# Performance work log

Hardware: AMD Instinct MI355X
Metric: run time of the kernel (lower is better)

## Reference

```python
"""Hybrid decoder block: parallel RWKV-7 time mixing and S5 complex-diagonal SSM branches merged by learned per-channel sigmoid gates, followed by a causal depthwise-conv gated MLP, with sandwich RMSNorm and 16 Hymba-style meta tokens.

Inputs: x (BATCH, SEQ, D_MODEL) float32 plus learned parameters (per-layer parameters carry a leading DEPTH axis).
Output: (BATCH, SEQ, D_MODEL); the meta-token positions are dropped.
"""
import math
import jax, jax.numpy as jnp
from jax import lax

D_MODEL = 1024
BATCH = 4
SEQ = 8192
DEPTH = 1

N_META = 16
RWKV_WIDTH = D_MODEL // 2
HEAD_DIM = 64
RWKV_HEADS = RWKV_WIDTH // HEAD_DIM
W_LORA = 64
A_LORA = 64
G_LORA = 128
RWKV_PROJ = 3 * RWKV_WIDTH + W_LORA + A_LORA + G_LORA
RWKV_SPLITS = [RWKV_WIDTH, 2 * RWKV_WIDTH, 3 * RWKV_WIDTH, 3 * RWKV_WIDTH + W_LORA, 3 * RWKV_WIDTH + W_LORA + A_LORA]
GN_EPS = 64e-5
S5_WIDTH = D_MODEL // 2
S5_GROUP = 16
S5_GROUPS = S5_WIDTH // S5_GROUP
S5_STATE = 64
N_BRANCH = 2
PROJ_WIDTH = RWKV_PROJ + S5_WIDTH + N_BRANCH * D_MODEL
D_FF = 2816
CONV_W = 3
RMS_EPS = 1e-6


def _rms_norm(x, g):
    xf = x.astype(jnp.float32)
    y = xf * lax.rsqrt(jnp.mean(xf * xf, axis=-1, keepdims=True) + RMS_EPS)
    return (y * g.astype(jnp.float32)).astype(x.dtype)


def _token_shift(p):
    return jnp.pad(p, ((0, 0), (1, 0), (0, 0)))[:, :-1, :]


def _rwkv7_step(S, inp):
    r_t, w_t, k_t, v_t, kk_t, b_t = inp
    sa = jnp.einsum('bhvk,bhk->bhv', S, -kk_t)
    S = S * w_t[:, :, None, :] + sa[..., None] * b_t[:, :, None, :] + v_t[..., None] * k_t[:, :, None, :]
    y = jnp.einsum('bhvk,bhk->bhv', S, r_t)
    return S, y


def _rwkv7_branch(p, mu, w0, w_up, a0, a_up, g_up, k_k, k_a, r_k, ln_g, ln_b, w_branch):
    f32 = jnp.float32
    bsz, t_len, _ = p.shape
    p = p + (_token_shift(p) - p) * mu
    r, k, v, wd, ad, gd = jnp.split(p, RWKV_SPLITS, axis=-1)
    w_log = -jax.nn.softplus(-(w0 + jnp.tanh(wd) @ w_up)) - 0.5
    decay = jnp.exp(-jnp.exp(w_log.astype(f32)))
    a = jax.nn.sigmoid(a0 + ad @ a_up)
    g = jax.nn.sigmoid(gd) @ g_up

    def heads(t):
        return t.astype(f32).reshape(bsz, t_len, RWKV_HEADS, HEAD_DIM)

    kk = heads(k * k_k)
    kk = kk / jnp.maximum(jnp.linalg.norm(kk, axis=-1, keepdims=True), 1e-12)
    k = k * (1 + (a - 1) * k_a)
    r_h, k_h, v_h, w_h, a_h = heads(r), heads(k), heads(v), heads(decay), heads(a)

    def tm(t):
        return jnp.moveaxis(t, 1, 0)

    s0 = jnp.zeros((bsz, RWKV_HEADS, HEAD_DIM, HEAD_DIM), f32)
    _, y = lax.scan(_rwkv7_step, s0, (tm(r_h), tm(w_h), tm(k_h), tm(v_h), tm(kk), tm(kk * a_h)))
    y = jnp.moveaxis(y, 0, 1)
    mean = jnp.mean(y, axis=-1, keepdims=True)
    var = jnp.mean(jnp.square(y - mean), axis=-1, keepdims=True)
    y = ((y - mean) * lax.rsqrt(var + GN_EPS)).reshape(bsz, t_len, RWKV_WIDTH)
    y = y * ln_g.astype(f32) + ln_b.astype(f32)
    bonus = jnp.sum(r_h * k_h * r_k.astype(f32), axis=-1, keepdims=True) * v_h
    y = (y + bonus.reshape(bsz, t_len, RWKV_WIDTH)) * g.astype(f32)
    return y.astype(p.dtype) @ w_branch


def _ssm_combine(e1, e2):
    a1, b1 = e1
    a2, b2 = e2
    return a1 * a2, a2 * b1 + b2


def _s5_branch(u, lam_re, lam_im, log_dt, b_re, b_im, c_re, c_im, d, w_glu):
    f32 = jnp.float32
    bsz, t_len, _ = u.shape
    ut = jnp.moveaxis(u.astype(f32).reshape(bsz, t_len, S5_GROUPS, S5_GROUP), 1, 0)
    lam = lax.complex(jnp.minimum(lam_re.astype(f32), -1e-4), lam_im.astype(f32))
    dt = jnp.exp(log_dt.astype(f32))[:, None]
    lam_bar = jnp.exp(lam * dt)
    b_bar = ((lam_bar - 1) / lam)[..., None] * lax.complex(b_re.astype(f32), b_im.astype(f32))
    bu = jnp.einsum('tbgh,gnh->tbgn', ut.astype(jnp.complex64), b_bar)
    a_el = jnp.broadcast_to(lam_bar, (t_len, 1) + lam_bar.shape)
    _, xs = lax.associative_scan(_ssm_combine, (a_el, bu), axis=0)
    c = lax.complex(c_re.astype(f32), c_im.astype(f32))
    y = jnp.einsum('tbgn,ghn->tbgh', xs, c).real + d.astype(f32).reshape(S5_GROUPS, S5_GROUP) * ut
    y = jnp.moveaxis(y, 0, 1).reshape(bsz, t_len, S5_WIDTH)
    y = jax.nn.gelu(y).astype(u.dtype)
    z = y @ w_glu
    return z[..., :D_MODEL] * jax.nn.sigmoid(z[..., D_MODEL:])


def _causal_dwconv(a, w, b):
    c = w.shape[-1]
    y = lax.conv_general_dilated(a, w[:, None, :].astype(a.dtype), window_strides=(1,),
                                 padding=[(CONV_W - 1, 0)], dimension_numbers=('NWC', 'WIO', 'NWC'),
                                 feature_group_count=c)
    return y + b


def setup_inputs(seed: int = 0) -> dict:
    key = jax.random.key(seed)
    ks = iter(jax.random.split(key, 40))
    L = DEPTH

    def nrm(shape, scale):
        return jax.random.normal(next(ks), shape, jnp.float32) * scale

    def unif(shape, lo, hi):
        return jax.random.uniform(next(ks), shape, jnp.float32, lo, hi)

    lam_im0 = jnp.broadcast_to(math.pi * jnp.arange(S5_STATE, dtype=jnp.float32), (L, S5_GROUPS, S5_STATE))
    return {
        "x": nrm((BATCH, SEQ, D_MODEL), 1.0),
        "meta_tokens": nrm((N_META, D_MODEL), 1.0),
        "norm_mix_pre": 1.0 + nrm((L, D_MODEL), 0.02),
        "norm_mix_post": 1.0 + nrm((L, D_MODEL), 0.02),
        "w_in": nrm((L, D_MODEL, PROJ_WIDTH), D_MODEL ** -0.5),
        "rwkv_shift_mu": unif((L, RWKV_PROJ), 0.0, 1.0),
        "rwkv_w0": unif((L, RWKV_WIDTH), -6.0, 1.0),
        "rwkv_w_up": nrm((L, W_LORA, RWKV_WIDTH), 0.1),
        "rwkv_a0": nrm((L, RWKV_WIDTH), 0.1),
        "rwkv_a_up": nrm((L, A_LORA, RWKV_WIDTH), 0.1),
        "rwkv_g_up": nrm((L, G_LORA, RWKV_WIDTH), G_LORA ** -0.5),
        "rwkv_k_k": 0.85 + nrm((L, RWKV_WIDTH), 0.02),
        "rwkv_k_a": 1.0 + nrm((L, RWKV_WIDTH), 0.02),
        "rwkv_r_k": nrm((L, RWKV_HEADS, HEAD_DIM), 0.1),
        "rwkv_ln_gain": 1.0 + nrm((L, RWKV_WIDTH), 0.02),
        "rwkv_ln_bias": nrm((L, RWKV_WIDTH), 0.02),
        "rwkv_w_branch": nrm((L, RWKV_WIDTH, D_MODEL), RWKV_WIDTH ** -0.5),
        "s5_lambda_re": -0.5 + nrm((L, S5_GROUPS, S5_STATE), 0.01),
        "s5_lambda_im": lam_im0 + nrm((L, S5_GROUPS, S5_STATE), 0.01),
        "s5_log_dt": unif((L, S5_GROUPS), math.log(1e-3), math.log(1e-1)),
        "s5_b_re": nrm((L, S5_GROUPS, S5_STATE, S5_GROUP), (2 * S5_GROUP) ** -0.5),
        "s5_b_im": nrm((L, S5_GROUPS, S5_STATE, S5_GROUP), (2 * S5_GROUP) ** -0.5),
        "s5_c_re": nrm((L, S5_GROUPS, S5_GROUP, S5_STATE), (2 * S5_STATE) ** -0.5),
        "s5_c_im": nrm((L, S5_GROUPS, S5_GROUP, S5_STATE), (2 * S5_STATE) ** -0.5),
        "s5_d": nrm((L, S5_WIDTH), 1.0),
        "s5_w_glu": nrm((L, S5_WIDTH, 2 * D_MODEL), S5_WIDTH ** -0.5),
        "w_out": nrm((L, D_MODEL, D_MODEL), D_MODEL ** -0.5),
        "norm_ffn_pre": 1.0 + nrm((L, D_MODEL), 0.02),
        "norm_ffn_post": 1.0 + nrm((L, D_MODEL), 0.02),
        "ffn_w_up": nrm((L, D_MODEL, 2 * D_FF), D_MODEL ** -0.5),
        "ffn_conv_w": nrm((L, CONV_W, D_FF), CONV_W ** -0.5),
        "ffn_conv_b": nrm((L, D_FF), 0.02),
        "ffn_w_down": nrm((L, D_FF, D_MODEL), D_FF ** -0.5),
    }


def reference(x, meta_tokens, norm_mix_pre, norm_mix_post, w_in, rwkv_shift_mu, rwkv_w0, rwkv_w_up,
              rwkv_a0, rwkv_a_up, rwkv_g_up, rwkv_k_k, rwkv_k_a, rwkv_r_k, rwkv_ln_gain, rwkv_ln_bias,
              rwkv_w_branch, s5_lambda_re, s5_lambda_im, s5_log_dt, s5_b_re, s5_b_im, s5_c_re, s5_c_im,
              s5_d, s5_w_glu, w_out, norm_ffn_pre, norm_ffn_post, ffn_w_up, ffn_conv_w, ffn_conv_b,
              ffn_w_down):
    bsz = x.shape[0]
    meta = jnp.broadcast_to(meta_tokens[None].astype(x.dtype), (bsz, N_META, D_MODEL))
    h = jnp.concatenate([meta, x], axis=1)
    for l in range(DEPTH):
        hn = _rms_norm(h, norm_mix_pre[l])
        proj = hn @ w_in[l]
        p_rwkv = proj[..., :RWKV_PROJ]
        u_s5 = proj[..., RWKV_PROJ:RWKV_PROJ + S5_WIDTH]
        gates = jax.nn.sigmoid(proj[..., RWKV_PROJ + S5_WIDTH:])
        y_a = _rwkv7_branch(p_rwkv, rwkv_shift_mu[l], rwkv_w0[l], rwkv_w_up[l], rwkv_a0[l], rwkv_a_up[l],
                            rwkv_g_up[l], rwkv_k_k[l], rwkv_k_a[l], rwkv_r_k[l], rwkv_ln_gain[l],
                            rwkv_ln_bias[l], rwkv_w_branch[l])
        y_b = _s5_branch(u_s5, s5_lambda_re[l], s5_lambda_im[l], s5_log_dt[l], s5_b_re[l], s5_b_im[l],
                         s5_c_re[l], s5_c_im[l], s5_d[l], s5_w_glu[l])
        mix = (gates[..., :D_MODEL] * y_a + gates[..., D_MODEL:] * y_b) @ w_out[l]
        h = h + _rms_norm(mix, norm_mix_post[l])
        hn = _rms_norm(h, norm_ffn_pre[l])
        up = hn @ ffn_w_up[l]
        a = _causal_dwconv(up[..., :D_FF], ffn_conv_w[l], ffn_conv_b[l])
        f = (jax.nn.gelu(a, approximate=True) * up[..., D_FF:]) @ ffn_w_down[l]
        h = h + _rms_norm(f, norm_ffn_post[l])
    return h[:, N_META:, :]
```

## Files before the change

kernel.hip:

```cpp
#include <hip/hip_runtime.h>
#include <hip/hip_cooperative_groups.h>
#include <cstdio>
#include <cstdint>
namespace cg = cooperative_groups;
#ifndef REPG
#define REPG 1
#endif
namespace pg8 {
#define PG8_LAS __attribute__((address_space(3)))
typedef unsigned short bf16_t;
typedef short bf16x8 __attribute__((ext_vector_type(8)));
typedef float f32x4 __attribute__((ext_vector_type(4)));
typedef unsigned u32x4 __attribute__((ext_vector_type(4)));
constexpr int BM = 256, BK = 64, HALF = 128, HTB = HALF * BK * 2  , STAGE_BYTES = 8 * HTB, NXCD = 8, WGM = 8;

__host__ __device__ __forceinline__ int lds_byte(int r, int c) { const int st = (r >> 4) * 2 + (c >> 5), rr = r & 15, cc = c & 31, ob = rr * 64 + cc * 2; return st * 1024 + (ob ^ (((ob >> 9) & 1) << 5)); }
__host__ __device__ __forceinline__ void stage_rc(int b, int& R, int& C) { const int st = b / 1024, sb = b % 1024, swz = sb ^ (((sb >> 9) & 1) << 5); R = (st >> 1) * 16 + swz / 64; C = (st & 1) * 32 + (swz % 64) / 2; }
__host__ __device__ __forceinline__ int perm32(int rho) { const int n = rho >> 4, i = rho & 15; return 8 * (i >> 2) + 4 * n + (i & 3); }

struct Unit { int pm, pn; };
struct Gemm { const bf16_t* A; const bf16_t* Bt; int M, N, K, lda, ldb; };

struct StaticOrder {
    int nM, nN, nwg, G, c;
// ... 149 lines not shown
#define REP3 1
#endif
#ifndef REP8
#define REP8 1
#endif
#ifndef REP4
#define REP4 1
#endif
#ifndef REP4S
#define REP4S 1
#endif
#ifndef REP2
#define REP2 1
#endif
#ifndef REP2S
#define REP2S 1
#endif
#define LAS __attribute__((address_space(3)))
typedef unsigned short bf16;
typedef float f32x4 __attribute__((ext_vector_type(4)));
typedef unsigned v4u __attribute__((ext_vector_type(4)));
typedef unsigned v2u __attribute__((ext_vector_type(2)));

constexpr int NB = 4, SEQ = 8192, D = 1024, TP = 8256, PADR = 48, MP = NB * TP;
constexpr int RW = 512, PROJW = 4352, DFF = 2816, UPW = 2 * DFF;
constexpr int C_K = 512, C_V = 1024, C_WD = 1536, C_AD = 1600, C_GD = 1664, C_U = 1792, C_GA = 2304, C_GB = 3328;
constexpr size_t QB = (size_t)MP * 512 * 2;
constexpr size_t WO_WIN = 1u << 20, WO_WBR = WO_WIN + (size_t)PROJW * D * 2, WO_WGLU = WO_WBR + (size_t)D * RW * 2, WO_WOUT = WO_WGLU + (size_t)2 * D * RW * 2,
                 WO_WUP = WO_WOUT + (size_t)D * D * 2, WO_WDN = WO_WUP + (size_t)UPW * D * 2, WO_END = WO_WDN + (size_t)D * DFF * 2;
static_assert(WO_END <= QB, "weights fit in the first quantum");
constexpr size_t WO_WUPT = WO_END, WO_AUPT = WO_WUPT + 65536, WO_GUPT = WO_AUPT + 65536, WO_END2 = WO_GUPT + 131072;
static_assert(WO_END2 <= QB, "small tables fit in the first quantum");
constexpr size_t WS_HN = QB, WS_GF = QB, WS_HF = 2 * QB, WS_PROJ = 3 * QB, WS_YR = 11 * QB + QB / 2, WS_QT = WS_YR + QB, WS_YB = WS_QT + QB, WS_BON = WS_YB + 2 * QB, WS_END = WS_BON + (size_t)MP * 8 * 4;
constexpr size_t WS_MIXIN = QB, WS_MIX = WS_YR, WS_HN2 = QB, WS_UP = 3 * QB, WS_F = QB;
constexpr int NCH = 129, NUNIT = NB * 8 * NCH, S5UNITS = NB * 32 * NCH;
constexpr size_t WO_BRT = WO_END2, WO_CRT = WO_BRT + 131072, WO_LAM = WO_CRT + 131072, WO_LAM64 = WO_LAM + 16384, WO_END3 = WO_LAM64 + 16384;
static_assert(WO_END3 <= QB, "S5 tables fit in the first quantum");
constexpr size_t WS_Z = WS_YB, WS_X0 = WS_Z + (size_t)NB * NCH * 4096 * 4, WS_S0 = WS_X0 + (size_t)NB * NCH * 4096 * 4;
static_assert(WS_S0 + QB <= WS_YB + 2 * QB, "S0 fits in the YB region");
static_assert(WS_END <= 536870912ull, "workspace");
constexpr int OP = 72, OPB = 64 * OP * 2, MISC_OFF = 17 * OPB;
constexpr int LDS_BYTES = 159744, XB_LDS_OFF = 159488;
typedef short bf16x8 __attribute__((ext_vector_type(8)));

__device__ __forceinline__ float bf2f(unsigned h) { return __uint_as_float(h << 16); }
__device__ __forceinline__ unsigned f2bf(float f) { unsigned u = __float_as_uint(f); return (u + 0x7fffu + ((u >> 16) & 1u)) >> 16; }
__device__ __forceinline__ unsigned pk2(float lo, float hi) { return f2bf(lo) | (f2bf(hi) << 16); }
__device__ __forceinline__ void unpack8(const v4u q, float (&o)[8]) {
    o[0] = __uint_as_float(q.x << 16); o[1] = __uint_as_float(q.x & 0xffff0000u); o[2] = __uint_as_float(q.y << 16); o[3] = __uint_as_float(q.y & 0xffff0000u);
    o[4] = __uint_as_float(q.z << 16); o[5] = __uint_as_float(q.z & 0xffff0000u); o[6] = __uint_as_float(q.w << 16); o[7] = __uint_as_float(q.w & 0xffff0000u);
}
__device__ __forceinline__ v4u pack8(const float (&o)[8]) { v4u w; w.x = pk2(o[0], o[1]); w.y = pk2(o[2], o[3]); w.z = pk2(o[4], o[5]); w.w = pk2(o[6], o[7]); return w; }
__device__ __forceinline__ float wave_sum(float v) {
#pragma unroll
    for (int o = 1; o < 64; o <<= 1) v += __shfl_xor(v, o);
    return v;
}
__device__ __forceinline__ float sigm(float x) { return 1.f / (1.f + __expf(-x)); }
__device__ __forceinline__ float gelu_t(float x) { const float z = 0.7978845608f * (x + 0.044715f * x * x * x); const float t = 1.f - 2.f / (__expf(2.f * z) + 1.f); return 0.5f * x * (1.f + t); }

#define SLOT(i) (ldsl + (i) * OPB)
__device__ __forceinline__ bf16x8 ldfrag(const LAS unsigned char* buf, int r0, int ks, int lane) { return *(const LAS bf16x8*)(buf + ((r0 + (lane & 15)) * OP + 32 * ks + 8 * (lane >> 4)) * 2); }
__device__ __forceinline__ f32x4 tmm(const LAS unsigned char* X, int x0, const LAS unsigned char* Y, int y0, f32x4 acc, int lane) {
#pragma unroll
    for (int ks = 0; ks < 2; ++ks) acc = __builtin_amdgcn_mfma_f32_16x16x32_bf16(ldfrag(X, x0, ks, lane), ldfrag(Y, y0, ks, lane), acc, 0, 0, 0);
    return acc; }
__device__ __forceinline__ void st4(LAS unsigned char* buf, int y, int x, f32x4 v) { *(LAS v2u*)(buf + (y * OP + x) * 2) = (v2u){pk2(v[0], v[1]), pk2(v[2], v[3])}; }
struct FStoreBf16 { bf16* O; int ldc;
    __device__ __forceinline__ void operator()(int row, int pn, int cw, f32x4 a00, f32x4 a01, f32x4 a10, f32x4 a11) const {
        bf16* p = O + (size_t)row * ldc + pn * 256 + cw;
        v4u w; w.x = pk2(a00[0], a00[1]); w.y = pk2(a00[2], a00[3]); w.z = pk2(a01[0], a01[1]); w.w = pk2(a01[2], a01[3]); *(v4u*)p = w;
        w.x = pk2(a10[0], a10[1]); w.y = pk2(a10[2], a10[3]); w.z = pk2(a11[0], a11[1]); w.w = pk2(a11[2], a11[3]); *(v4u*)(p + 128) = w; } };
struct FStoreF32 { float* O; int ldc;
    __device__ __forceinline__ void operator()(int row, int pn, int cw, f32x4 a00, f32x4 a01, f32x4 a10, f32x4 a11) const {
        float* p = O + (size_t)row * ldc + pn * 256 + cw;
        *(f32x4*)p = a00; *(f32x4*)(p + 4) = a01; *(f32x4*)(p + 128) = a10; *(f32x4*)(p + 132) = a11; } };
struct FGlu { bf16* YB;
    __device__ __forceinline__ void operator()(int row, int pn, int cw, f32x4 a00, f32x4 a01, f32x4 a10, f32x4 a11) const {
        float y[8];
#pragma unroll
        for (int e = 0; e < 4; ++e) { y[e] = a00[e] * sigm(a10[e]); y[4 + e] = a01[e] * sigm(a11[e]); }
        *(v4u*)(YB + (size_t)row * D + pn * 128 + cw) = pack8(y); } };
struct FMixin { const bf16* PROJ; const bf16* YB; bf16* MIXIN;
    __device__ __forceinline__ void one(int row, int col, f32x4 a0, f32x4 a1) const {
        float ga[8], gb[8], yb[8], o[8];
        unpack8(*(const v4u*)(PROJ + (size_t)row * PROJW + C_GA + col), ga); unpack8(*(const v4u*)(PROJ + (size_t)row * PROJW + C_GB + col), gb);
        unpack8(*(const v4u*)(YB + (size_t)row * D + col), yb);
#pragma unroll
        for (int e = 0; e < 4; ++e) { o[e] = sigm(ga[e]) * a0[e] + sigm(gb[e]) * yb[e]; o[4 + e] = sigm(ga[4 + e]) * a1[e] + sigm(gb[4 + e]) * yb[4 + e]; }
        *(v4u*)(MIXIN + (size_t)row * D + col) = pack8(o); }
    __device__ __forceinline__ void operator()(int row, int pn, int cw, f32x4 a00, f32x4 a01, f32x4 a10, f32x4 a11) const {
        one(row, pn * 256 + cw, a00, a01); one(row, pn * 256 + 128 + cw, a10, a11); } };

template <bool OUT> __device__ __forceinline__ void s5_unit(int id, bf16* PROJ, const bf16* BRT, const bf16* CRT, const float* LAM, const float* dvec, float* Z, const float* X0, LAS unsigned char* wl, int lane) {
    const int b = id / (32 * NCH), rem = id % (32 * NCH), g = rem / NCH, c0 = rem % NCH, row0 = b * TP + 64 * c0, lj = lane & 15, lq = lane >> 4, n = lane;
    LAS float* BU = (LAS float*)wl; LAS unsigned char* Xs = wl + 10240;
    const bf16x8 zf = {0, 0, 0, 0, 0, 0, 0, 0};
    bf16x8 bfrag[8];
#pragma unroll
    for (int nt = 0; nt < 8; ++nt) bfrag[nt] = lq < 2 ? *(const bf16x8*)(BRT + ((size_t)(g * 128 + 16 * nt + lj) * 16 + 8 * lq)) : zf;
    bf16x8 cfrag[4]; float dd[4];
    if (OUT) {
#pragma unroll
        for (int ks = 0; ks < 4; ++ks) cfrag[ks] = *(const bf16x8*)(CRT + ((size_t)(g * 16 + lj) * 128 + 32 * ks + 8 * lq));
#pragma unroll
        for (int r = 0; r < 4; ++r) dd[r] = dvec[g * 16 + 4 * lq + r];
    }
    const float lr = LAM[(g * 64 + n) * 2], li = LAM[(g * 64 + n) * 2 + 1];
    const size_t zi = ((size_t)(b * NCH + c0)) * 4096 + g * 128 + n;
    float xr = 0.f, xi = 0.f;
    if (OUT) { xr = X0[zi]; xi = X0[zi + 64]; }
#pragma unroll 1
    for (int rd2 = 0; rd2 < 4 * REP4S; ++rd2) { const int rd = rd2 / REP4S; const bool lastrep = (rd2 % REP4S) == REP4S - 1; const float sxr = xr, sxi = xi;
        bf16* up = PROJ + (size_t)(row0 + 16 * rd + lj) * PROJW + C_U + g * 16;
        const bf16x8 ufrag = lq < 2 ? *(const bf16x8*)(up + 8 * lq) : zf;
        v2u u4 = {0u, 0u}; if (OUT) u4 = *(const v2u*)(up + 4 * lq);
#pragma unroll
        for (int nt = 0; nt < 8; ++nt) { const f32x4 d = __builtin_amdgcn_mfma_f32_16x16x32_bf16(ufrag, bfrag[nt], (f32x4){0.f, 0.f, 0.f, 0.f}, 0, 0, 0);
// ... 101 lines not shown
            else XB_SPIN(xb_ld(&bar[XB_TOPGEN]) == tg, bar);
            __builtin_amdgcn_fence(__ATOMIC_ACQUIRE, "agent");
            xb_add(&bar[XB_XGEN(b.x)], 1u);
            asm volatile("s_waitcnt vmcnt(0)" ::: "memory");
        } else {
            XB_SPIN(xb_ld(&bar[XB_XGEN(b.x)]) == gen, bar);
            __builtin_amdgcn_fence(__ATOMIC_ACQUIRE, "agent");
            asm volatile("s_waitcnt vmcnt(0)" ::: "memory");
        }
    }
    __syncthreads();
}

typedef const __attribute__((address_space(4))) Args* KArgsP;
__device__ __forceinline__ KArgsP kargs() { KArgsP p = (KArgsP)__builtin_amdgcn_kernarg_segment_ptr(); asm volatile("" : "+s"(p)); return p; }
#define PHASE_PTRS KArgsP ka = kargs(); unsigned char* ws = ka->ws; \
    const float* x = ka->in[0]; const float* meta = ka->in[1]; \
    bf16* WIN_T = (bf16*)(ws + WO_WIN); bf16* WBR_T = (bf16*)(ws + WO_WBR); bf16* WGLU_T = (bf16*)(ws + WO_WGLU); bf16* WOUT_T = (bf16*)(ws + WO_WOUT); \
    bf16* WUP_T = (bf16*)(ws + WO_WUP); bf16* WDN_T = (bf16*)(ws + WO_WDN); \
    bf16* HN = (bf16*)(ws + WS_HN); bf16* PROJ = (bf16*)(ws + WS_PROJ); \
    bf16* GF = (bf16*)(ws + WS_GF); bf16* HF = (bf16*)(ws + WS_HF); bf16* YR = (bf16*)(ws + WS_YR); bf16* QT = (bf16*)(ws + WS_QT); float* BON = (float*)(ws + WS_BON); \
    bf16* BRT = (bf16*)(ws + WO_BRT); bf16* CRT = (bf16*)(ws + WO_CRT); float* LAM = (float*)(ws + WO_LAM); float* LAM64 = (float*)(ws + WO_LAM64); float* ZB = (float*)(ws + WS_Z); float* X0B = (float*)(ws + WS_X0); bf16* S0B = (bf16*)(ws + WS_S0); \
    bf16* WUPT = (bf16*)(ws + WO_WUPT); bf16* AUPT = (bf16*)(ws + WO_AUPT); bf16* GUPT = (bf16*)(ws + WO_GUPT); \
    bf16* YB = (bf16*)(ws + WS_YB); bf16* MIXIN = (bf16*)(ws + WS_MIXIN); float* MIX = (float*)(ws + WS_MIX); bf16* HN2 = (bf16*)(ws + WS_HN2); bf16* UP = (bf16*)(ws + WS_UP); bf16* FB = (bf16*)(ws + WS_F);
__global__ void __launch_bounds__(512, 2) mega(Args a_unused) {
    extern __shared__ __attribute__((aligned(16))) unsigned char lds[];
    cg::grid_group grid = cg::this_grid();
    const int tid = threadIdx.x, lane = tid & 63, wave = __builtin_amdgcn_readfirstlane(tid >> 6);
    const int G = gridDim.x, gw = blockIdx.x * 8 + wave, NGW = G * 8;
    LAS unsigned char* ldsl = (LAS unsigned char*)lds;
    if (tid < 2) *(volatile LAS unsigned*)(ldsl + XB_LDS_OFF + 4 * tid) = 0u;
    if (blockIdx.x == 0) { unsigned* bw = (unsigned*)kargs()->ws; for (int i = tid; i < XCD_BAR_WORDS; i += 512) bw[i] = 0u; }

    { PHASE_PTRS
    {
        float* scr = (float*)(lds + wave * 16384);
        constexpr int I0 = 16 * 136, I1 = 8 * 32, I2 = 8 * 64, I3 = 16 * 32, I4 = 16 * 176, I5 = 44 * 32, I6 = 16, I7 = 16, I8 = 32;
        for (int rep_ = 0; rep_ < REP0; ++rep_)
        for (int it = gw; it < I0 + I1 + I2 + I3 + I4 + I5 + I6 + I7 + I8; it += NGW) {
            int r = it;
            if (r < I0) { transpose_item(ka->in[4], D, PROJW, WIN_T, 0, scr, r, lane); continue; } r -= I0;
            if (r < I1) { transpose_item(ka->in[16], RW, D, WBR_T, 0, scr, r, lane); continue; } r -= I1;
            if (r < I2) { transpose_item(ka->in[25], RW, 2 * D, WGLU_T, 1, scr, r, lane); continue; } r -= I2;
            if (r < I3) { transpose_item(ka->in[26], D, D, WOUT_T, 0, scr, r, lane); continue; } r -= I3;
            if (r < I4) { transpose_item(ka->in[29], D, UPW, WUP_T, 0, scr, r, lane); continue; } r -= I4;
            if (r < I5) { transpose_item(ka->in[32], DFF, D, WDN_T, 0, scr, r, lane); continue; } r -= I5;
            if (r < I6) { transpose_item(ka->in[7], 64, RW, WUPT, 0, scr, r, lane); continue; } r -= I6;
// ... 1 lines not shown
            transpose_item(ka->in[10], 128, RW, GUPT, 0, scr, r, lane);
        }
        {
            const int gt = blockIdx.x * 512 + tid;
            if (gt < 2048) {
                const int g = gt >> 6, n = gt & 63;
                const float lre = fminf(ka->in[17][gt], -1e-4f), lim = ka->in[18][gt], dt = __expf(ka->in[19][g]);
                const float mag = __expf(lre * dt); float sn, cs; sincosf(lim * dt, &sn, &cs);
                const float lbr = mag * cs, lbi = mag * sn;
                LAM[gt * 2] = lbr; LAM[gt * 2 + 1] = lbi;
                const float m64 = __expf(64.f * lre * dt); float s64, c64; sincosf(64.f * lim * dt, &s64, &c64);
                LAM64[gt * 2] = m64 * c64; LAM64[gt * 2 + 1] = m64 * s64;
                const float den = lre * lre + lim * lim, nr = lbr - 1.f, ni = lbi;
                const float cr = (nr * lre + ni * lim) / den, ci = (ni * lre - nr * lim) / den;
                for (int i = 0; i < 16; ++i) { const float br = ka->in[20][gt * 16 + i], bi = ka->in[21][gt * 16 + i];
                    BRT[(size_t)(g * 128 + n) * 16 + i] = (bf16)f2bf(cr * br - ci * bi); BRT[(size_t)(g * 128 + 64 + n) * 16 + i] = (bf16)f2bf(cr * bi + ci * br); }
            }
            for (int idx = gt; idx < 32 * 16 * 128; idx += G * 512) { const int n2 = idx & 127, gh = idx >> 7;
                CRT[idx] = (bf16)f2bf(n2 < 64 ? ka->in[22][gh * 64 + n2] : -ka->in[23][gh * 64 + n2 - 64]); }
        }
        const float* g = ka->in[2];
        for (int rep_ = 0; rep_ < REP0; ++rep_)
        for (int row = gw; row < MP; row += NGW) {
            const int b = row / TP, j = row - b * TP;
            v2u* o = (v2u*)(HN + (size_t)row * D) + lane;
            if (j < PADR) {
#pragma unroll
                for (int jj = 0; jj < 4; ++jj) o[64 * jj] = (v2u){0u, 0u};
                continue; }
            const float* src = j < 64 ? meta + (size_t)(j - PADR) * D : x + ((size_t)b * SEQ + (j - 64)) * D;
            f32x4 v[4]; float ss = 0.f;
#pragma unroll
            for (int jj = 0; jj < 4; ++jj) { v[jj] = ((const f32x4*)src)[lane + 64 * jj]; ss += (v[jj].x * v[jj].x + v[jj].y * v[jj].y) + (v[jj].z * v[jj].z + v[jj].w * v[jj].w); }
            const float rstd = rsqrtf(wave_sum(ss) * (1.f / D) + 1e-6f);
#pragma unroll
            for (int jj = 0; jj < 4; ++jj) { const f32x4 g4 = ((const f32x4*)g)[lane + 64 * jj];
                o[64 * jj] = (v2u){pk2(v[jj].x * rstd * g4.x, v[jj].y * rstd * g4.y), pk2(v[jj].z * rstd * g4.z, v[jj].w * rstd * g4.w)}; }
        }
    }
    }
    grid.sync();
    const XcdBarrier xb = xcd_barrier_post((unsigned*)kargs()->ws, (volatile LAS unsigned*)(ldsl + XB_LDS_OFF));
    { PHASE_PTRS
    { pg8::Gemm g{HN, WIN_T, MP, PROJW, D, D, D}; pg8::StaticOrder S; S.init(MP, PROJW, G, (int)blockIdx.x);
      pg8::EpiF<FStoreBf16> E{{PROJ, PROJW}};
      pg8::gemm_phase<pg8::EpiF<FStoreBf16>, pg8::StaticOrder, true, true>(ldsl, g, S, E); }
    }
    xcd_barrier(xb);
    { PHASE_PTRS
    {
        const float* mu = ka->in[5]; const float* w0 = ka->in[6]; const float* a0 = ka->in[8]; const float* k_k = ka->in[11]; const float* k_a = ka->in[12]; const float* r_k = ka->in[13];
        float* tot = (float*)(lds + MISC_OFF); float* WCs = tot + 512;
        float* WLf = (float*)(lds + 13 * OPB); float* ALf = WLf + 64 * 68;
        const int ty = wave >> 1, txb = 2 * (wave & 1), lj = lane & 15, lq = lane >> 4, y0 = 16 * ty, yy = y0 + lj;
        for (int rep_ = 0; rep_ < REP2; ++rep_)
        for (int unit = blockIdx.x; unit < NUNIT; unit += G) {
            const int c0 = unit % NCH, bh = unit / NCH, b = bh >> 3, h = bh & 7, row0 = b * TP + 64 * c0, tq = wave, c = lane, hc = h * 64 + c;
            float rs[8], ks[8], vs[8];
            {
                float rv[9], kv[9], vv[9], wdv[9], adv[9];
#pragma unroll
                for (int i = 0; i < 9; ++i) {
                    const bool valid = (c0 > 0) || (8 * tq + i > 0);
                    const bf16* p = PROJ + (size_t)(row0 + 8 * tq + i - (valid ? 1 : 0)) * PROJW;
                    rv[i] = valid ? bf2f(p[hc]) : 0.f; kv[i] = valid ? bf2f(p[C_K + hc]) : 0.f; vv[i] = valid ? bf2f(p[C_V + hc]) : 0.f;
                    wdv[i] = valid ? bf2f(p[C_WD + c]) : 0.f; adv[i] = valid ? bf2f(p[C_AD + c]) : 0.f;
                }
                const float mur = mu[hc], muk = mu[C_K + hc], muv = mu[C_V + hc], muw = mu[C_WD + c], mua = mu[C_AD + c];
#pragma unroll
                for (int u = 0; u < 8; ++u) {
                    rs[u] = rv[u + 1] + (rv[u] - rv[u + 1]) * mur; ks[u] = kv[u + 1] + (kv[u] - kv[u + 1]) * muk; vs[u] = vv[u + 1] + (vv[u] - vv[u + 1]) * muv;
                    const float wd = wdv[u + 1] + (wdv[u] - wdv[u + 1]) * muw, ad = adv[u + 1] + (adv[u] - adv[u + 1]) * mua;
                    *(LAS bf16*)(SLOT(11) + ((8 * tq + u) * OP + c) * 2) = (bf16)f2bf(tanhf(wd));
                    *(LAS bf16*)(SLOT(12) + ((8 * tq + u) * OP + c) * 2) = (bf16)f2bf(ad);
                }
            }
            __syncthreads();
#pragma unroll
            for (int e = 0; e < 2; ++e) {
                const int x0 = 16 * (txb + e), xs = x0 + 4 * lq;
                f32x4 aw = {0.f, 0.f, 0.f, 0.f}, aa = {0.f, 0.f, 0.f, 0.f};
#pragma unroll
                for (int kq = 0; kq < 2; ++kq) {
                    const bf16x8 fw = *(const bf16x8*)(WUPT + (size_t)(h * 64 + x0 + lj) * 64 + 32 * kq + 8 * lq);
                    const bf16x8 fa = *(const bf16x8*)(AUPT + (size_t)(h * 64 + x0 + lj) * 64 + 32 * kq + 8 * lq);
                    aw = __builtin_amdgcn_mfma_f32_16x16x32_bf16(fw, ldfrag(SLOT(11), y0, kq, lane), aw, 0, 0, 0);
                    aa = __builtin_amdgcn_mfma_f32_16x16x32_bf16(fa, ldfrag(SLOT(12), y0, kq, lane), aa, 0, 0, 0);
                }
                *(f32x4*)(WLf + yy * 68 + xs) = aw; *(f32x4*)(ALf + yy * 68 + xs) = aa;
            }
            __syncthreads();
            {
                float lw[8], av[8], cum[8];
                const float w0c = w0[hc], a0c = a0[hc], kkc = k_k[hc], kac = k_a[hc], rkc = r_k[hc];
#pragma unroll
                for (int u = 0; u < 8; ++u) { const int t = 8 * tq + u; lw[u] = -0.60653066f * sigm(w0c + WLf[t * 68 + c]); av[u] = sigm(a0c + ALf[t * 68 + c]); }
// ... 156 lines not shown
            const int ch = (unit - 32) * 512 + tid, b = ch >> 11, gn = ch & 2047;
            const float l64r = LAM64[gn * 2], l64i = LAM64[gn * 2 + 1];
            const size_t cb = (size_t)b * NCH * 4096 + (gn >> 6) * 128 + (gn & 63);
            float xr = 0.f, xi = 0.f;
            for (int c0 = 0; c0 < NCH; c0 += 8) {
                float zr[8], zi[8];
#pragma unroll
                for (int u = 0; u < 8; ++u) { const int cc = c0 + u < NCH ? c0 + u : NCH - 1; zr[u] = ZB[cb + (size_t)cc * 4096]; zi[u] = ZB[cb + (size_t)cc * 4096 + 64]; }
#pragma unroll
                for (int u = 0; u < 8; ++u) if (c0 + u < NCH) {
                    X0B[cb + (size_t)(c0 + u) * 4096] = xr; X0B[cb + (size_t)(c0 + u) * 4096 + 64] = xi;
                    const float nxr = l64r * xr - l64i * xi + zr[u], nxi = l64r * xi + l64i * xr + zi[u]; xr = nxr; xi = nxi; }
            }
        }
    }
    }
    xcd_barrier(xb);
    { PHASE_PTRS
    {
        const float* mu = ka->in[5]; const float* ln_g = ka->in[14]; const float* ln_b = ka->in[15];
        LAS unsigned char* SG = ldsl; float* Yf = (float*)(lds + 17408); float* Gf32 = Yf + 64 * 68;
        const int ty = wave >> 1, txb = 2 * (wave & 1), lj = lane & 15, lq = lane >> 4, y0 = 16 * ty, yy = y0 + lj;
        for (int unit = blockIdx.x; unit < NUNIT; unit += G) for (int rep_ = 0; rep_ < REP4; ++rep_) {
            const int c0 = unit % NCH, bh = unit / NCH, b = bh >> 3, h = bh & 7, row0 = b * TP + 64 * c0, tq = wave, c = lane, hc = h * 64 + c;
            float vs[8];
            {
                float vv[9], g0[9], g1[9];
#pragma unroll
                for (int i = 0; i < 9; ++i) {
                    const bool valid = (c0 > 0) || (8 * tq + i > 0);
                    const bf16* p = PROJ + (size_t)(row0 + 8 * tq + i - (valid ? 1 : 0)) * PROJW;
                    vv[i] = valid ? bf2f(p[C_V + hc]) : 0.f; g0[i] = valid ? bf2f(p[C_GD + c]) : 0.f; g1[i] = valid ? bf2f(p[C_GD + 64 + c]) : 0.f;
                }
                const float muv = mu[C_V + hc], mg0 = mu[C_GD + c], mg1 = mu[C_GD + 64 + c];
#pragma unroll
                for (int u = 0; u < 8; ++u) {
                    vs[u] = vv[u + 1] + (vv[u] - vv[u + 1]) * muv;
                    *(LAS bf16*)(SG + ((8 * tq + u) * 136 + c) * 2) = (bf16)f2bf(sigm(g0[u + 1] + (g0[u] - g0[u + 1]) * mg0));
                    *(LAS bf16*)(SG + ((8 * tq + u) * 136 + 64 + c) * 2) = (bf16)f2bf(sigm(g1[u + 1] + (g1[u] - g1[u + 1]) * mg1));
                }
            }
#pragma unroll
            for (int e = 0; e < 2; ++e) {
                const int tx = txb + e, xs = 16 * tx + 4 * lq;
                f32x4 v = {0.f, 0.f, 0.f, 0.f};
                if (c0 > 0) {
                    const bf16* sp = S0B + (size_t)(unit - 1) * 4096; const bf16* qp = QT + (size_t)unit * 4096;
#pragma unroll
                    for (int kq = 0; kq < 2; ++kq) {
                        const v2u s0 = *(const v2u*)(sp + ((tx * 4 + 2 * kq + (lq >> 1)) * 64 + 16 * (2 * (lq & 1)) + lj) * 4);
                        const v2u s1 = *(const v2u*)(sp + ((tx * 4 + 2 * kq + (lq >> 1)) * 64 + 16 * (2 * (lq & 1) + 1) + lj) * 4);
                        const v4u sw = {s0.x, s0.y, s1.x, s1.y};
                        const bf16x8 qf = *(const bf16x8*)(qp + yy * 64 + 32 * kq + 8 * lq);
                        v = __builtin_amdgcn_mfma_f32_16x16x32_bf16(__builtin_bit_cast(bf16x8, sw), qf, v, 0, 0, 0);
// ... 28 lines not shown
                    if (rep_ == REP4 - 1) YR[(size_t)(row0 + t) * RW + hc] = (bf16)f2bf((yn + bonus) * Gf32[t * 68 + c]);
                }
            }
            __syncthreads();
        }
        for (int wu = gw; wu < S5UNITS; wu += NGW) s5_unit<true>(wu, PROJ, BRT, CRT, LAM, ka->in[24], ZB, X0B, ldsl + wave * 14592, lane);
    }
    }
    xcd_barrier(xb);
    { PHASE_PTRS
    { pg8::Gemm g{PROJ + C_U, WGLU_T, MP, 2 * D, RW, PROJW, RW}; pg8::StaticOrder S; S.init(MP, 2 * D, G, (int)blockIdx.x);
      pg8::EpiF<FGlu> E{{YB}};
      pg8::gemm_phase<pg8::EpiF<FGlu>, pg8::StaticOrder, true, true>(ldsl, g, S, E); }
    }
    xcd_barrier(xb);
    { PHASE_PTRS
    { pg8::Gemm g{YR, WBR_T, MP, D, RW, RW, RW}; pg8::StaticOrder S; S.init(MP, D, G, (int)blockIdx.x);
      pg8::EpiF<FMixin> E{{PROJ, YB, MIXIN}};
      pg8::gemm_phase<pg8::EpiF<FMixin>, pg8::StaticOrder, true, true>(ldsl, g, S, E); }
    }
    xcd_barrier(xb);
    { PHASE_PTRS
    { pg8::Gemm g{MIXIN, WOUT_T, MP, D, D, D, D}; pg8::StaticOrder S; S.init(MP, D, G, (int)blockIdx.x);
      pg8::EpiF<FStoreF32> E{{MIX, D}};
      pg8::gemm_phase<pg8::EpiF<FStoreF32>, pg8::StaticOrder, true, true>(ldsl, g, S, E); }
    }
    xcd_barrier(xb);
    { PHASE_PTRS
    {
        const float* gp = ka->in[3]; const float* gf = ka->in[27];
        for (int rep_ = 0; rep_ < REP8; ++rep_)
        for (int row = gw; row < MP; row += NGW) {
            const int b = row / TP, j = row - b * TP;
            v2u* o = (v2u*)(HN2 + (size_t)row * D) + lane;
            if (j < PADR) {
#pragma unroll
                for (int jj = 0; jj < 4; ++jj) o[64 * jj] = (v2u){0u, 0u};
                continue; }
            const float* src = j < 64 ? meta + (size_t)(j - PADR) * D : x + ((size_t)b * SEQ + (j - 64)) * D;
            const f32x4* mr = (const f32x4*)(MIX + (size_t)row * D);
            f32x4 m[4], hv[4]; float ss = 0.f;
#pragma unroll
            for (int jj = 0; jj < 4; ++jj) { m[jj] = mr[lane + 64 * jj]; hv[jj] = ((const f32x4*)src)[lane + 64 * jj]; ss += (m[jj].x * m[jj].x + m[jj].y * m[jj].y) + (m[jj].z * m[jj].z + m[jj].w * m[jj].w); }
            const float rstd = rsqrtf(wave_sum(ss) * (1.f / D) + 1e-6f); float s2 = 0.f;
#pragma unroll
            for (int jj = 0; jj < 4; ++jj) { const f32x4 g4 = ((const f32x4*)gp)[lane + 64 * jj]; hv[jj] = hv[jj] + m[jj] * rstd * g4;
                s2 += (hv[jj].x * hv[jj].x + hv[jj].y * hv[jj].y) + (hv[jj].z * hv[jj].z + hv[jj].w * hv[jj].w); }
            const float rstd2 = rsqrtf(wave_sum(s2) * (1.f / D) + 1e-6f);
            if (j >= 64) { f32x4* od = (f32x4*)(ka->out + ((size_t)b * SEQ + (j - 64)) * D);
#pragma unroll
                for (int jj = 0; jj < 4; ++jj) od[lane + 64 * jj] = hv[jj]; }
#pragma unroll
            for (int jj = 0; jj < 4; ++jj) { const f32x4 g4 = ((const f32x4*)gf)[lane + 64 * jj];
                o[64 * jj] = (v2u){pk2(hv[jj].x * rstd2 * g4.x, hv[jj].y * rstd2 * g4.y), pk2(hv[jj].z * rstd2 * g4.z, hv[jj].w * rstd2 * g4.w)}; }
        }
    }
    }
    xcd_barrier(xb);
    { PHASE_PTRS
    { pg8::Gemm g{HN2, WUP_T, MP, UPW, D, D, D}; pg8::StaticOrder S; S.init(MP, UPW, G, (int)blockIdx.x);
      pg8::EpiF<FStoreBf16> E{{UP, UPW}};
      pg8::gemm_phase<pg8::EpiF<FStoreBf16>, pg8::StaticOrder, true, true>(ldsl, g, S, E); }
    }
    xcd_barrier(xb);
    { PHASE_PTRS
    {
        const float* cw = ka->in[30]; const float* cb = ka->in[31];
        const size_t total = (size_t)MP * (DFF / 8);
        for (size_t idx = (size_t)blockIdx.x * 512 + tid; idx < total; idx += (size_t)G * 512) {
            const int row = (int)(idx / (DFF / 8)), c = (int)(idx % (DFF / 8)) * 8, j = row % TP;
            const bf16* p = UP + (size_t)row * UPW + c;
            float a0[8], a1[8], a2[8], gt[8], o[8];
            unpack8(*(const v4u*)p, a0); unpack8(*(const v4u*)(p + DFF), gt);
            if (j >= 1) unpack8(*(const v4u*)(p - UPW), a1); else {
#pragma unroll
                for (int e = 0; e < 8; ++e) a1[e] = 0.f; }
            if (j >= 2) unpack8(*(const v4u*)(p - 2 * UPW), a2); else {
#pragma unroll
                for (int e = 0; e < 8; ++e) a2[e] = 0.f; }
#pragma unroll
            for (int e = 0; e < 8; ++e) { const float cv = cw[c + e] * a2[e] + cw[DFF + c + e] * a1[e] + cw[2 * DFF + c + e] * a0[e] + cb[c + e]; o[e] = gelu_t(cv) * gt[e]; }
            *(v4u*)(UP + (size_t)row * UPW + DFF + c) = pack8(o);
        }
    }
    }
    xcd_barrier(xb);
    { PHASE_PTRS
    { pg8::Gemm g{UP + DFF, WDN_T, MP, D, DFF, UPW, DFF}; pg8::StaticOrder S; S.init(MP, D, G, (int)blockIdx.x);
      pg8::EpiF<FStoreBf16> E{{FB, D}};
      pg8::gemm_phase<pg8::EpiF<FStoreBf16>, pg8::StaticOrder, true, true>(ldsl, g, S, E); }
    }
    xcd_barrier(xb);
    { PHASE_PTRS
    {
        const float* gq = ka->in[28];
        for (int r = gw; r < NB * SEQ; r += NGW) {
            const int b = r / SEQ, t = r - b * SEQ; const int row = b * TP + 64 + t;
            const v2u* fr = (const v2u*)(FB + (size_t)row * D);
            f32x4 fv[4]; float ss = 0.f;
#pragma unroll
            for (int jj = 0; jj < 4; ++jj) { const v2u q = fr[lane + 64 * jj]; fv[jj] = (f32x4){__uint_as_float(q.x << 16), __uint_as_float(q.x & 0xffff0000u), __uint_as_float(q.y << 16), __uint_as_float(q.y & 0xffff0000u)};
                ss += (fv[jj].x * fv[jj].x + fv[jj].y * fv[jj].y) + (fv[jj].z * fv[jj].z + fv[jj].w * fv[jj].w); }
            const float rstd = rsqrtf(wave_sum(ss) * (1.f / D) + 1e-6f);
            f32x4* od = (f32x4*)(ka->out + (size_t)r * D);
#pragma unroll
            for (int jj = 0; jj < 4; ++jj) { const f32x4 g4 = ((const f32x4*)gq)[lane + 64 * jj]; od[lane + 64 * jj] = od[lane + 64 * jj] + fv[jj] * rstd * g4; }
        }
    }
    }
}

extern "C" void kernel_launch(void* const* d_in, const int* in_sizes, int n_in, void* d_out, int out_size, void* d_ws, size_t ws_size, hipStream_t stream) {
    static int grid = 0;
    if (grid == 0) {
        if (n_in != 33 || ws_size < WS_END) { fprintf(stderr, "kernel_launch: unexpected n_in %d / ws_size %zu\n", n_in, ws_size); grid = -1; return; }
        int dev = 0, cus = 0, per_cu = 0;
        (void)hipGetDevice(&dev); (void)hipDeviceGetAttribute(&cus, hipDeviceAttributeMultiprocessorCount, dev);
        (void)hipFuncSetAttribute((const void*)mega, hipFuncAttributeMaxDynamicSharedMemorySize, LDS_BYTES);
        (void)hipOccupancyMaxActiveBlocksPerMultiprocessor(&per_cu, (const void*)mega, 512, LDS_BYTES);
        if (per_cu < 1) { fprintf(stderr, "kernel_launch: occupancy query says %d blocks/CU\n", per_cu); per_cu = 1; }
// ... 12 lines not shown
```

Before: 2.251 ms.

## Move meta/pad rows to tail, trim down-proj GEMM, bf16 mix output, DPP reductions

Row layout is reordered so the real tokens occupy the first NB*SEQ rows and the per-batch meta/pad rows sit in a tail block. With that layout the conv-GELU pass and the FFN down-projection GEMM skip the meta rows, and the final RMSNorm indexes rows directly. Several unrelated changes ride along: the mix GEMM writes bf16 instead of f32, wave_sum uses DPP plus readlane in place of shuffle-xor, bf16 packing uses the hardware convert builtin, and tanhf is replaced by an exp-based tanh. These cut GEMM rows, memory traffic and ALU work, at some cost in precision on the mix output and the tanh.

```diff
diff --git a/kernel.hip b/kernel.hip
--- a/kernel.hip
+++ b/kernel.hip
@@ -195,7 +195,8 @@
 typedef unsigned v4u __attribute__((ext_vector_type(4)));
 typedef unsigned v2u __attribute__((ext_vector_type(2)));
 
-constexpr int NB = 4, SEQ = 8192, D = 1024, TP = 8256, PADR = 48, MP = NB * TP;
+constexpr int NB = 4, SEQ = 8192, D = 1024, PADR = 48, NREAL = NB * SEQ, MP = NREAL + NB * 64;
+__device__ __forceinline__ int chunk_row0(int b, int c0) { return c0 == 0 ? NREAL + 64 * b : b * SEQ + 64 * (c0 - 1); }
 constexpr int RW = 512, PROJW = 4352, DFF = 2816, UPW = 2 * DFF;
 constexpr int C_K = 512, C_V = 1024, C_WD = 1536, C_AD = 1600, C_GD = 1664, C_U = 1792, C_GA = 2304, C_GB = 3328;
 constexpr size_t QB = (size_t)MP * 512 * 2;
@@ -217,18 +218,21 @@
 typedef short bf16x8 __attribute__((ext_vector_type(8)));
 
 __device__ __forceinline__ float bf2f(unsigned h) { return __uint_as_float(h << 16); }
-__device__ __forceinline__ unsigned f2bf(float f) { unsigned u = __float_as_uint(f); return (u + 0x7fffu + ((u >> 16) & 1u)) >> 16; }
-__device__ __forceinline__ unsigned pk2(float lo, float hi) { return f2bf(lo) | (f2bf(hi) << 16); }
+typedef float f32x2_t __attribute__((ext_vector_type(2))); typedef __bf16 bf16x2_t __attribute__((ext_vector_type(2)));
+__device__ __forceinline__ unsigned pk2(float lo, float hi) { const f32x2_t v = {lo, hi}; const bf16x2_t b = __builtin_convertvector(v, bf16x2_t); return __builtin_bit_cast(unsigned, b); }
+__device__ __forceinline__ unsigned f2bf(float f) { return pk2(f, 0.f) & 0xffffu; }
 __device__ __forceinline__ void unpack8(const v4u q, float (&o)[8]) {
     o[0] = __uint_as_float(q.x << 16); o[1] = __uint_as_float(q.x & 0xffff0000u); o[2] = __uint_as_float(q.y << 16); o[3] = __uint_as_float(q.y & 0xffff0000u);
     o[4] = __uint_as_float(q.z << 16); o[5] = __uint_as_float(q.z & 0xffff0000u); o[6] = __uint_as_float(q.w << 16); o[7] = __uint_as_float(q.w & 0xffff0000u);
 }
 __device__ __forceinline__ v4u pack8(const float (&o)[8]) { v4u w; w.x = pk2(o[0], o[1]); w.y = pk2(o[2], o[3]); w.z = pk2(o[4], o[5]); w.w = pk2(o[6], o[7]); return w; }
+template <int CTRL> __device__ __forceinline__ float dppf(float v) { return __int_as_float(__builtin_amdgcn_update_dpp(0, __float_as_int(v), CTRL, 0xf, 0xf, true)); }
 __device__ __forceinline__ float wave_sum(float v) {
-#pragma unroll
-    for (int o = 1; o < 64; o <<= 1) v += __shfl_xor(v, o);
-    return v;
-}
+    v += dppf<0xB1>(v); v += dppf<0x4E>(v); v += dppf<0x141>(v); v += dppf<0x140>(v);
+    const int iv = __float_as_int(v);
+    return (__int_as_float(__builtin_amdgcn_readlane(iv, 0)) + __int_as_float(__builtin_amdgcn_readlane(iv, 16))) + (__int_as_float(__builtin_amdgcn_readlane(iv, 32)) + __int_as_float(__builtin_amdgcn_readlane(iv, 48)));
+}
+__device__ __forceinline__ float tanh_fast(float x) { return 1.f - 2.f / (__expf(2.f * x) + 1.f); }
 __device__ __forceinline__ float sigm(float x) { return 1.f / (1.f + __expf(-x)); }
 __device__ __forceinline__ float gelu_t(float x) { const float z = 0.7978845608f * (x + 0.044715f * x * x * x); const float t = 1.f - 2.f / (__expf(2.f * z) + 1.f); return 0.5f * x * (1.f + t); }
 
@@ -266,7 +270,7 @@
         one(row, pn * 256 + cw, a00, a01); one(row, pn * 256 + 128 + cw, a10, a11); } };
 
 template <bool OUT> __device__ __forceinline__ void s5_unit(int id, bf16* PROJ, const bf16* BRT, const bf16* CRT, const float* LAM, const float* dvec, float* Z, const float* X0, LAS unsigned char* wl, int lane) {
-    const int b = id / (32 * NCH), rem = id % (32 * NCH), g = rem / NCH, c0 = rem % NCH, row0 = b * TP + 64 * c0, lj = lane & 15, lq = lane >> 4, n = lane;
+    const int b = id / (32 * NCH), rem = id % (32 * NCH), g = rem / NCH, c0 = rem % NCH, row0 = chunk_row0(b, c0), lj = lane & 15, lq = lane >> 4, n = lane;
     LAS float* BU = (LAS float*)wl; LAS unsigned char* Xs = wl + 10240;
     const bf16x8 zf = {0, 0, 0, 0, 0, 0, 0, 0};
     bf16x8 bfrag[8];
@@ -414,7 +418,7 @@
     bf16* GF = (bf16*)(ws + WS_GF); bf16* HF = (bf16*)(ws + WS_HF); bf16* YR = (bf16*)(ws + WS_YR); bf16* QT = (bf16*)(ws + WS_QT); float* BON = (float*)(ws + WS_BON); \
     bf16* BRT = (bf16*)(ws + WO_BRT); bf16* CRT = (bf16*)(ws + WO_CRT); float* LAM = (float*)(ws + WO_LAM); float* LAM64 = (float*)(ws + WO_LAM64); float* ZB = (float*)(ws + WS_Z); float* X0B = (float*)(ws + WS_X0); bf16* S0B = (bf16*)(ws + WS_S0); \
     bf16* WUPT = (bf16*)(ws + WO_WUPT); bf16* AUPT = (bf16*)(ws + WO_AUPT); bf16* GUPT = (bf16*)(ws + WO_GUPT); \
-    bf16* YB = (bf16*)(ws + WS_YB); bf16* MIXIN = (bf16*)(ws + WS_MIXIN); float* MIX = (float*)(ws + WS_MIX); bf16* HN2 = (bf16*)(ws + WS_HN2); bf16* UP = (bf16*)(ws + WS_UP); bf16* FB = (bf16*)(ws + WS_F);
+    bf16* YB = (bf16*)(ws + WS_YB); bf16* MIXIN = (bf16*)(ws + WS_MIXIN); bf16* MIX = (bf16*)(ws + WS_MIX); bf16* HN2 = (bf16*)(ws + WS_HN2); bf16* UP = (bf16*)(ws + WS_UP); bf16* FB = (bf16*)(ws + WS_F);
 __global__ void __launch_bounds__(512, 2) mega(Args a_unused) {
     extern __shared__ __attribute__((aligned(16))) unsigned char lds[];
     cg::grid_group grid = cg::this_grid();
@@ -462,13 +466,13 @@
         const float* g = ka->in[2];
         for (int rep_ = 0; rep_ < REP0; ++rep_)
         for (int row = gw; row < MP; row += NGW) {
-            const int b = row / TP, j = row - b * TP;
+            const int j = row < NREAL ? 64 : ((row - NREAL) & 63);
             v2u* o = (v2u*)(HN + (size_t)row * D) + lane;
             if (j < PADR) {
 #pragma unroll
                 for (int jj = 0; jj < 4; ++jj) o[64 * jj] = (v2u){0u, 0u};
                 continue; }
-            const float* src = j < 64 ? meta + (size_t)(j - PADR) * D : x + ((size_t)b * SEQ + (j - 64)) * D;
+            const float* src = j < 64 ? meta + (size_t)(j - PADR) * D : x + (size_t)row * D;
             f32x4 v[4]; float ss = 0.f;
 #pragma unroll
             for (int jj = 0; jj < 4; ++jj) { v[jj] = ((const f32x4*)src)[lane + 64 * jj]; ss += (v[jj].x * v[jj].x + v[jj].y * v[jj].y) + (v[jj].z * v[jj].z + v[jj].w * v[jj].w); }
@@ -495,14 +499,14 @@
         const int ty = wave >> 1, txb = 2 * (wave & 1), lj = lane & 15, lq = lane >> 4, y0 = 16 * ty, yy = y0 + lj;
         for (int rep_ = 0; rep_ < REP2; ++rep_)
         for (int unit = blockIdx.x; unit < NUNIT; unit += G) {
-            const int c0 = unit % NCH, bh = unit / NCH, b = bh >> 3, h = bh & 7, row0 = b * TP + 64 * c0, tq = wave, c = lane, hc = h * 64 + c;
+            const int c0 = unit % NCH, bh = unit / NCH, b = bh >> 3, h = bh & 7, row0 = chunk_row0(b, c0), prow = (c0 == 1) ? NREAL + 64 * b + 63 : row0 - 1, tq = wave, c = lane, hc = h * 64 + c;
             float rs[8], ks[8], vs[8];
             {
                 float rv[9], kv[9], vv[9], wdv[9], adv[9];
 #pragma unroll
                 for (int i = 0; i < 9; ++i) {
                     const bool valid = (c0 > 0) || (8 * tq + i > 0);
-                    const bf16* p = PROJ + (size_t)(row0 + 8 * tq + i - (valid ? 1 : 0)) * PROJW;
+                    const int rr_ = 8 * tq + i - 1; const bf16* p = PROJ + (size_t)(rr_ >= 0 ? row0 + rr_ : (valid ? prow : row0)) * PROJW;
                     rv[i] = valid ? bf2f(p[hc]) : 0.f; kv[i] = valid ? bf2f(p[C_K + hc]) : 0.f; vv[i] = valid ? bf2f(p[C_V + hc]) : 0.f;
                     wdv[i] = valid ? bf2f(p[C_WD + c]) : 0.f; adv[i] = valid ? bf2f(p[C_AD + c]) : 0.f;
                 }
@@ -511,7 +515,7 @@
                 for (int u = 0; u < 8; ++u) {
                     rs[u] = rv[u + 1] + (rv[u] - rv[u + 1]) * mur; ks[u] = kv[u + 1] + (kv[u] - kv[u + 1]) * muk; vs[u] = vv[u + 1] + (vv[u] - vv[u + 1]) * muv;
                     const float wd = wdv[u + 1] + (wdv[u] - wdv[u + 1]) * muw, ad = adv[u + 1] + (adv[u] - adv[u + 1]) * mua;
-                    *(LAS bf16*)(SLOT(11) + ((8 * tq + u) * OP + c) * 2) = (bf16)f2bf(tanhf(wd));
+                    *(LAS bf16*)(SLOT(11) + ((8 * tq + u) * OP + c) * 2) = (bf16)f2bf(tanh_fast(wd));
                     *(LAS bf16*)(SLOT(12) + ((8 * tq + u) * OP + c) * 2) = (bf16)f2bf(ad);
                 }
             }
@@ -714,14 +718,14 @@
         LAS unsigned char* SG = ldsl; float* Yf = (float*)(lds + 17408); float* Gf32 = Yf + 64 * 68;
         const int ty = wave >> 1, txb = 2 * (wave & 1), lj = lane & 15, lq = lane >> 4, y0 = 16 * ty, yy = y0 + lj;
         for (int unit = blockIdx.x; unit < NUNIT; unit += G) for (int rep_ = 0; rep_ < REP4; ++rep_) {
-            const int c0 = unit % NCH, bh = unit / NCH, b = bh >> 3, h = bh & 7, row0 = b * TP + 64 * c0, tq = wave, c = lane, hc = h * 64 + c;
+            const int c0 = unit % NCH, bh = unit / NCH, b = bh >> 3, h = bh & 7, row0 = chunk_row0(b, c0), prow = (c0 == 1) ? NREAL + 64 * b + 63 : row0 - 1, tq = wave, c = lane, hc = h * 64 + c;
             float vs[8];
             {
                 float vv[9], g0[9], g1[9];
 #pragma unroll
                 for (int i = 0; i < 9; ++i) {
                     const bool valid = (c0 > 0) || (8 * tq + i > 0);
-                    const bf16* p = PROJ + (size_t)(row0 + 8 * tq + i - (valid ? 1 : 0)) * PROJW;
+                    const int rr_ = 8 * tq + i - 1; const bf16* p = PROJ + (size_t)(rr_ >= 0 ? row0 + rr_ : (valid ? prow : row0)) * PROJW;
                     vv[i] = valid ? bf2f(p[C_V + hc]) : 0.f; g0[i] = valid ? bf2f(p[C_GD + c]) : 0.f; g1[i] = valid ? bf2f(p[C_GD + 64 + c]) : 0.f;
                 }
                 const float muv = mu[C_V + hc], mg0 = mu[C_GD + c], mg1 = mu[C_GD + 64 + c];
@@ -796,8 +800,8 @@
     xcd_barrier(xb);
     { PHASE_PTRS
     { pg8::Gemm g{MIXIN, WOUT_T, MP, D, D, D, D}; pg8::StaticOrder S; S.init(MP, D, G, (int)blockIdx.x);
-      pg8::EpiF<FStoreF32> E{{MIX, D}};
-      pg8::gemm_phase<pg8::EpiF<FStoreF32>, pg8::StaticOrder, true, true>(ldsl, g, S, E); }
+      pg8::EpiF<FStoreBf16> E{{MIX, D}};
+      pg8::gemm_phase<pg8::EpiF<FStoreBf16>, pg8::StaticOrder, true, true>(ldsl, g, S, E); }
     }
     xcd_barrier(xb);
     { PHASE_PTRS
@@ -805,23 +809,23 @@
         const float* gp = ka->in[3]; const float* gf = ka->in[27];
         for (int rep_ = 0; rep_ < REP8; ++rep_)
         for (int row = gw; row < MP; row += NGW) {
-            const int b = row / TP, j = row - b * TP;
+            const int j = row < NREAL ? 64 : ((row - NREAL) & 63);
             v2u* o = (v2u*)(HN2 + (size_t)row * D) + lane;
             if (j < PADR) {
 #pragma unroll
                 for (int jj = 0; jj < 4; ++jj) o[64 * jj] = (v2u){0u, 0u};
                 continue; }
-            const float* src = j < 64 ? meta + (size_t)(j - PADR) * D : x + ((size_t)b * SEQ + (j - 64)) * D;
-            const f32x4* mr = (const f32x4*)(MIX + (size_t)row * D);
+            const float* src = j < 64 ? meta + (size_t)(j - PADR) * D : x + (size_t)row * D;
+            const v2u* mr = (const v2u*)(MIX + (size_t)row * D);
             f32x4 m[4], hv[4]; float ss = 0.f;
 #pragma unroll
-            for (int jj = 0; jj < 4; ++jj) { m[jj] = mr[lane + 64 * jj]; hv[jj] = ((const f32x4*)src)[lane + 64 * jj]; ss += (m[jj].x * m[jj].x + m[jj].y * m[jj].y) + (m[jj].z * m[jj].z + m[jj].w * m[jj].w); }
+            for (int jj = 0; jj < 4; ++jj) { { const v2u q = mr[lane + 64 * jj]; m[jj] = (f32x4){__uint_as_float(q.x << 16), __uint_as_float(q.x & 0xffff0000u), __uint_as_float(q.y << 16), __uint_as_float(q.y & 0xffff0000u)}; } hv[jj] = ((const f32x4*)src)[lane + 64 * jj]; ss += (m[jj].x * m[jj].x + m[jj].y * m[jj].y) + (m[jj].z * m[jj].z + m[jj].w * m[jj].w); }
             const float rstd = rsqrtf(wave_sum(ss) * (1.f / D) + 1e-6f); float s2 = 0.f;
 #pragma unroll
             for (int jj = 0; jj < 4; ++jj) { const f32x4 g4 = ((const f32x4*)gp)[lane + 64 * jj]; hv[jj] = hv[jj] + m[jj] * rstd * g4;
                 s2 += (hv[jj].x * hv[jj].x + hv[jj].y * hv[jj].y) + (hv[jj].z * hv[jj].z + hv[jj].w * hv[jj].w); }
             const float rstd2 = rsqrtf(wave_sum(s2) * (1.f / D) + 1e-6f);
-            if (j >= 64) { f32x4* od = (f32x4*)(ka->out + ((size_t)b * SEQ + (j - 64)) * D);
+            if (j >= 64) { f32x4* od = (f32x4*)(ka->out + (size_t)row * D);
 #pragma unroll
                 for (int jj = 0; jj < 4; ++jj) od[lane + 64 * jj] = hv[jj]; }
 #pragma unroll
@@ -840,18 +844,14 @@
     { PHASE_PTRS
     {
         const float* cw = ka->in[30]; const float* cb = ka->in[31];
-        const size_t total = (size_t)MP * (DFF / 8);
-        for (size_t idx = (size_t)blockIdx.x * 512 + tid; idx < total; idx += (size_t)G * 512) {
-            const int row = (int)(idx / (DFF / 8)), c = (int)(idx % (DFF / 8)) * 8, j = row % TP;
+        const unsigned total = (unsigned)NREAL * (DFF / 8);
+        for (unsigned idx = blockIdx.x * 512u + tid; idx < total; idx += (unsigned)G * 512u) {
+            const int row = (int)(idx / (unsigned)(DFF / 8)), c = (int)(idx % (unsigned)(DFF / 8)) * 8, j = row & (SEQ - 1), mrow = NREAL + 64 * (row >> 13) + 63;
             const bf16* p = UP + (size_t)row * UPW + c;
             float a0[8], a1[8], a2[8], gt[8], o[8];
             unpack8(*(const v4u*)p, a0); unpack8(*(const v4u*)(p + DFF), gt);
-            if (j >= 1) unpack8(*(const v4u*)(p - UPW), a1); else {
-#pragma unroll
-                for (int e = 0; e < 8; ++e) a1[e] = 0.f; }
-            if (j >= 2) unpack8(*(const v4u*)(p - 2 * UPW), a2); else {
-#pragma unroll
-                for (int e = 0; e < 8; ++e) a2[e] = 0.f; }
+            unpack8(*(const v4u*)(j >= 1 ? p - UPW : UP + (size_t)mrow * UPW + c), a1);
+            unpack8(*(const v4u*)(j >= 2 ? p - 2 * UPW : UP + (size_t)(mrow - 1 + j) * UPW + c), a2);
 #pragma unroll
             for (int e = 0; e < 8; ++e) { const float cv = cw[c + e] * a2[e] + cw[DFF + c + e] * a1[e] + cw[2 * DFF + c + e] * a0[e] + cb[c + e]; o[e] = gelu_t(cv) * gt[e]; }
             *(v4u*)(UP + (size_t)row * UPW + DFF + c) = pack8(o);
@@ -860,7 +860,7 @@
     }
     xcd_barrier(xb);
     { PHASE_PTRS
-    { pg8::Gemm g{UP + DFF, WDN_T, MP, D, DFF, UPW, DFF}; pg8::StaticOrder S; S.init(MP, D, G, (int)blockIdx.x);
+    { pg8::Gemm g{UP + DFF, WDN_T, NREAL, D, DFF, UPW, DFF}; pg8::StaticOrder S; S.init(NREAL, D, G, (int)blockIdx.x);
       pg8::EpiF<FStoreBf16> E{{FB, D}};
       pg8::gemm_phase<pg8::EpiF<FStoreBf16>, pg8::StaticOrder, true, true>(ldsl, g, S, E); }
     }
@@ -869,7 +869,7 @@
     {
         const float* gq = ka->in[28];
         for (int r = gw; r < NB * SEQ; r += NGW) {
-            const int b = r / SEQ, t = r - b * SEQ; const int row = b * TP + 64 + t;
+            const int row = r;
             const v2u* fr = (const v2u*)(FB + (size_t)row * D);
             f32x4 fv[4]; float ss = 0.f;
 #pragma unroll
```

After: 2.155 ms. 4.3% less time.
